# Performance work log

Measured on AMD Instinct MI355X. Metric: run time of the kernel, lower is better.

Reference implementation:

```python
import numpy as np
import jax
import jax.numpy as jnp
from jax import lax


D_MODEL = 1024
BATCH = 8
SEQ = 2048
DEPTH = 2

HEAD_DIM = 64
A_HEADS = D_MODEL // (4 * HEAD_DIM)
IDX_HEADS = 4
IDX_DIM = 64
DSA_TOPK = 256
B_HEADS = D_MODEL // (2 * HEAD_DIM)
B_WIDTH = B_HEADS * HEAD_DIM
DECAY_LORA = 64
AAA_LORA = 64
GATE_LORA = 128
GN_EPS = 64e-5
C_HEADS = D_MODEL // (4 * HEAD_DIM)
CMP_LEN = 32
CMP_STRIDE = 16
CMP_HID = 256
SEL_LEN = 64
SEL_TOPN = 16
WIN = 512
Q_BLOCK = 128
ROPE_THETA = 10000.0
NORM_EPS = 1e-6
NEG = -1e30
MIX_WIDTH = A_HEADS * HEAD_DIM + B_WIDTH + C_HEADS * HEAD_DIM
A_COLS = (A_HEADS * HEAD_DIM, HEAD_DIM, HEAD_DIM, IDX_HEADS * IDX_DIM, IDX_DIM, IDX_HEADS)
B_COLS = (B_WIDTH, B_WIDTH, B_WIDTH, DECAY_LORA, AAA_LORA, GATE_LORA)
C_COLS = (C_HEADS * HEAD_DIM, 6 * HEAD_DIM, 3 * C_HEADS)
IN_COLS = sum(A_COLS) + sum(B_COLS) + sum(C_COLS)
FFN_HIDDEN = ((8 * D_MODEL // 3 + 255) // 256) * 256


def rms_norm(x, g, eps=NORM_EPS):
    xf = x.astype(jnp.float32)
    y = xf * lax.rsqrt(jnp.mean(xf * xf, axis=-1, keepdims=True) + eps)
    return (y * g.astype(jnp.float32)).astype(x.dtype)


def rope(x, pos):
    half = x.shape[-1] // 2
    inv = ROPE_THETA ** (-jnp.arange(half, dtype=jnp.float32) / half)
    ang = pos.astype(jnp.float32)[..., None] * inv
    cos, sin = jnp.cos(ang), jnp.sin(ang)
    xf = x.astype(jnp.float32)
    x1, x2 = xf[..., :half], xf[..., half:]
    return jnp.concatenate([x1 * cos - x2 * sin, x2 * cos + x1 * sin], axis=-1).astype(x.dtype)


def split_cols(z, sizes):
    return jnp.split(z, np.cumsum(sizes)[:-1].tolist(), axis=-1)


def attend(q, k, v, valid):
    s = jnp.einsum('bqhd,bqkd->bqhk', q, k, preferred_element_type=jnp.float32) * HEAD_DIM ** -0.5
    s = jnp.where(valid[:, :, None, :], s, -jnp.inf)
    p = jax.nn.softmax(s, axis=-1).astype(v.dtype)
    return jnp.einsum('bqhk,bqkd->bqhd', p, v)


def dsa_mixer(q, k, v, iq, ik, iw, q_g, k_g):
    B, T = q.shape[:2]
    pos = jnp.arange(T)
    q = rope(rms_norm(q, q_g), pos[:, None])
    k = rope(rms_norm(k, k_g), pos)
    iq = rope(iq, pos[:, None]).astype(jnp.float32)
    ik = rope(ik, pos).astype(jnp.float32)
    iw = iw.astype(jnp.float32)
    topk = min(DSA_TOPK, T // 4)

    def block(i):
        t0 = i * Q_BLOCK
        tq = t0 + jnp.arange(Q_BLOCK)
        qb = lax.dynamic_slice_in_dim(q, t0, Q_BLOCK, axis=1)
        iqb = lax.dynamic_slice_in_dim(iq, t0, Q_BLOCK, axis=1)
        iwb = lax.dynamic_slice_in_dim(iw, t0, Q_BLOCK, axis=1)
        score = jnp.einsum('bqh,bqhs->bqs', iwb,
                           jax.nn.relu(jnp.einsum('bqhd,bsd->bqhs', iqb, ik)))
        score = jnp.where(pos[None, None, :] <= tq[None, :, None], score, -jnp.inf)
        _, idx = lax.top_k(score, topk)
        ks = jax.vmap(lambda kb, ib: kb[ib])(k, idx)
        vs = jax.vmap(lambda vb, ib: vb[ib])(v, idx)
        return attend(qb, ks, vs, idx <= tq[None, :, None])

    o = lax.map(block, jnp.arange(T // Q_BLOCK))
    return jnp.moveaxis(o, 0, 1).reshape(B, T, A_HEADS * HEAD_DIM)


def rwkv7_mixer(zb, mu, w0, w2, a0, a2, g2, k_k, k_a, r_k, ln_w, ln_b):
    B, T, _ = zb.shape
    f32 = jnp.float32
    z_prev = jnp.pad(zb, ((0, 0), (1, 0), (0, 0)))[:, :-1]
    z = zb + (z_prev - zb) * mu
    r, k, v, wd, ad, gd = split_cols(z, B_COLS)
    w_log = -jax.nn.softplus(-(w0 + jnp.tanh(wd) @ w2).astype(f32)) - 0.5
    decay = jnp.exp(-jnp.exp(w_log))
    a = jax.nn.sigmoid((a0 + ad @ a2).astype(f32))
    g = jax.nn.sigmoid(gd) @ g2
    hs = lambda t: t.reshape(B, T, B_HEADS, HEAD_DIM)
    kk = hs((k * k_k).astype(f32))
    kk = kk / jnp.maximum(jnp.linalg.norm(kk, axis=-1, keepdims=True), 1e-12)
    k = hs(k.astype(f32) * (1.0 + (a - 1.0) * k_a))
    r, v, a, decay = hs(r.astype(f32)), hs(v.astype(f32)), hs(a), hs(decay)

    def step(S, inp):
        r_t, w_t, k_t, v_t, kk_t, a_t = inp
        sa = jnp.einsum('bhij,bhj->bhi', S, kk_t)
        S = (S * w_t[:, :, None, :] - sa[..., None] * (kk_t * a_t)[:, :, None, :]
             + v_t[..., None] * k_t[:, :, None, :])
        return S, jnp.einsum('bhij,bhj->bhi', S, r_t)

    xs = tuple(jnp.moveaxis(t, 1, 0) for t in (r, decay, k, v, kk, a))
    S0 = jnp.zeros((B, B_HEADS, HEAD_DIM, HEAD_DIM), f32)
    _, y = lax.scan(step, S0, xs)
    y = jnp.moveaxis(y, 0, 1)
    mean = jnp.mean(y, axis=-1, keepdims=True)
    var = jnp.mean((y - mean) ** 2, axis=-1, keepdims=True)
    y = ((y - mean) * lax.rsqrt(var + GN_EPS)).reshape(B, T, B_WIDTH) * ln_w + ln_b
    bonus = jnp.sum(r * k * r_k, axis=-1, keepdims=True) * v
    y = (y + bonus.reshape(B, T, B_WIDTH)) * g
    return y.astype(zb.dtype)


def nsa_mixer(q, kc, vc, ks, vs, kw, vw, gates, q_g, k_g, pe, w1, w2):
    B, T = q.shape[:2]
    f32 = jnp.float32
    pos = jnp.arange(T)
    scale = HEAD_DIM ** -0.5
    q = rope(rms_norm(q, q_g), pos[:, None])
    n_cmp = (T - CMP_LEN) // CMP_STRIDE + 1
    starts = np.arange(n_cmp) * CMP_STRIDE
    end_pos = starts + CMP_LEN - 1
    blk_idx = starts[:, None] + np.arange(CMP_LEN)[None, :]

    def compress(x, j):
        blk = x[:, blk_idx] + pe[j]
        h = jax.nn.gelu(blk.reshape(B, n_cmp, CMP_LEN * HEAD_DIM) @ w1[j])
        return h @ w2[j]

    k_cmp = rope(rms_norm(compress(kc, 0), k_g), jnp.asarray(end_pos))
    v_cmp = compress(vc, 1)
    s = jnp.einsum('bthd,bnd->bhtn', q, k_cmp, preferred_element_type=f32) * scale
    cmp_valid = jnp.asarray(end_pos)[None, :] <= pos[:, None]
    p = jax.nn.softmax(jnp.where(cmp_valid, s, NEG), axis=-1) * cmp_valid
    o_cmp = jnp.einsum('bhtn,bnd->bthd', p.astype(vc.dtype), v_cmp)
    n_blk = T // SEL_LEN
    sel_start = np.arange(n_blk) * SEL_LEN
    overlap = ((starts[:, None] <= sel_start[None, :] + SEL_LEN - 1)
               & (end_pos[:, None] >= sel_start[None, :])).astype(np.float32)
    imp = jnp.einsum('bhtn,nj->btj', p, jnp.asarray(overlap))
    blk = jnp.arange(n_blk)
    cur = pos // SEL_LEN
    admissible = blk[None, :] * SEL_LEN <= pos[:, None]
    forced = (blk[None, :] == 0) | (blk[None, :] == cur[:, None]) | (blk[None, :] == cur[:, None] - 1)
    imp = jnp.where(admissible, jnp.where(forced, jnp.inf, imp), -jnp.inf)
    top_n = min(SEL_TOPN, n_blk)
    _, sel = lax.top_k(imp, top_n)
    ks = rope(rms_norm(ks, k_g), pos)
    kw = rope(rms_norm(kw, k_g), pos)
    ks_blk = ks.reshape(B, n_blk, SEL_LEN, HEAD_DIM)
    vs_blk = vs.reshape(B, n_blk, SEL_LEN, HEAD_DIM)
    kw_pad = jnp.pad(kw, ((0, 0), (WIN, 0), (0, 0)))
    vw_pad = jnp.pad(vw, ((0, 0), (WIN, 0), (0, 0)))
    in_blk = jnp.arange(SEL_LEN)

    def block(i):
        t0 = i * Q_BLOCK
        tq = t0 + jnp.arange(Q_BLOCK)
        qb = lax.dynamic_slice_in_dim(q, t0, Q_BLOCK, axis=1)
        selb = lax.dynamic_slice_in_dim(sel, t0, Q_BLOCK, axis=1)
        kg = jax.vmap(lambda kb, ib: kb[ib])(ks_blk, selb).reshape(B, Q_BLOCK, top_n * SEL_LEN, HEAD_DIM)
        vg = jax.vmap(lambda vb, ib: vb[ib])(vs_blk, selb).reshape(B, Q_BLOCK, top_n * SEL_LEN, HEAD_DIM)
        kpos = (selb[..., None] * SEL_LEN + in_blk).reshape(B, Q_BLOCK, top_n * SEL_LEN)
        o_slc = attend(qb, kg, vg, kpos <= tq[None, :, None])
        kwb = lax.dynamic_slice_in_dim(kw_pad, t0, WIN + Q_BLOCK, axis=1)
        vwb = lax.dynamic_slice_in_dim(vw_pad, t0, WIN + Q_BLOCK, axis=1)
        wpos = t0 - WIN + jnp.arange(WIN + Q_BLOCK)
        wvalid = ((wpos[None, :] <= tq[:, None]) & (wpos[None, :] > tq[:, None] - WIN)
                  & (wpos[None, :] >= 0))
        sw = jnp.einsum('bqhd,bkd->bqhk', qb, kwb, preferred_element_type=f32) * scale
        sw = jnp.where(wvalid[None, :, None, :], sw, -jnp.inf)
        o_win = jnp.einsum('bqhk,bkd->bqhd', jax.nn.softmax(sw, axis=-1).astype(vwb.dtype), vwb)
        return o_slc, o_win

    o_slc, o_win = lax.map(block, jnp.arange(T // Q_BLOCK))
    unblock = lambda o: jnp.moveaxis(o, 0, 1).reshape(B, T, C_HEADS, HEAD_DIM)
    g = jax.nn.sigmoid(gates.astype(f32)).reshape(B, T, C_HEADS, 3)
    o = g[..., 0:1] * o_cmp + g[..., 1:2] * unblock(o_slc) + g[..., 2:3] * unblock(o_win)
    return o.reshape(B, T, C_HEADS * HEAD_DIM).astype(q.dtype)


def setup_inputs(seed: int = 0) -> dict:
    key = jax.random.key(seed)
    ks = iter(jax.random.split(key, 32))
    nrm = lambda shape, s: jax.random.normal(next(ks), shape, jnp.float32) * s
    L, D = DEPTH, D_MODEL
    return {
        'x': nrm((BATCH, SEQ, D), 1.0),
        'c': nrm((BATCH, D), 1.0),
        'ada_w': nrm((L, D, 6 * D), 0.5 * D ** -0.5),
        'ada_b': nrm((L, 6 * D), 0.01),
        'norm1_g': 1.0 + nrm((L, D), 0.02),
        'w_in': nrm((L, D, IN_COLS), D ** -0.5),
        'dsa_q_g': 1.0 + nrm((L, HEAD_DIM), 0.02),
        'dsa_k_g': 1.0 + nrm((L, HEAD_DIM), 0.02),
        'rwkv_mu': jax.random.uniform(next(ks), (L, sum(B_COLS)), jnp.float32),
        'rwkv_w0': nrm((L, B_WIDTH), 0.5),
        'rwkv_w2': nrm((L, DECAY_LORA, B_WIDTH), DECAY_LORA ** -0.5),
        'rwkv_a0': nrm((L, B_WIDTH), 0.1),
        'rwkv_a2': nrm((L, AAA_LORA, B_WIDTH), AAA_LORA ** -0.5),
        'rwkv_g2': nrm((L, GATE_LORA, B_WIDTH), GATE_LORA ** -0.5),
        'rwkv_k_k': 0.85 + nrm((L, B_WIDTH), 0.05),
        'rwkv_k_a': 1.0 + nrm((L, B_WIDTH), 0.05),
        'rwkv_r_k': nrm((L, B_HEADS, HEAD_DIM), 0.1),
        'rwkv_ln_w': 1.0 + nrm((L, B_WIDTH), 0.02),
        'rwkv_ln_b': nrm((L, B_WIDTH), 0.01),
        'nsa_q_g': 1.0 + nrm((L, HEAD_DIM), 0.02),
        'nsa_k_g': 1.0 + nrm((L, HEAD_DIM), 0.02),
        'nsa_pe': nrm((L, 2, CMP_LEN, HEAD_DIM), 0.02),
        'nsa_w1': nrm((L, 2, CMP_LEN * HEAD_DIM, CMP_HID), (CMP_LEN * HEAD_DIM) ** -0.5),
        'nsa_w2': nrm((L, 2, CMP_HID, HEAD_DIM), CMP_HID ** -0.5),
        'w_out': nrm((L, MIX_WIDTH, D), MIX_WIDTH ** -0.5),
        'norm2_g': 1.0 + nrm((L, D), 0.02),
        'ffn_wi': nrm((L, D, 2 * FFN_HIDDEN), D ** -0.5),
# ... rest of the reference not shown
```

## Files before the change

### kernel.hip

```cpp
#include <hip/hip_runtime.h>
#include <hip/hip_cooperative_groups.h>
#include <cstdio>
#include <cstdint>
namespace cg = cooperative_groups;

typedef _Float16 h16;
typedef _Float16 half8 __attribute__((ext_vector_type(8)));
typedef _Float16 half4 __attribute__((ext_vector_type(4)));
typedef float f32x4 __attribute__((ext_vector_type(4)));
typedef float f32x16 __attribute__((ext_vector_type(16)));
#define LAS __attribute__((address_space(3)))
#define DI __device__ __forceinline__

constexpr int D = 1024, NB = 8, T = 2048, M = NB * T, FF = 2816, DEPTH = 2;
constexpr int ZC = 3328;
constexpr int C_QA = 0, C_KA = 256, C_VA = 320, C_IQ = 384, C_IK = 640, C_IW = 704;
constexpr int C_R = 768, C_K = 1280, C_V = 1792, C_WD = 2304;
constexpr int C_QC = 2560, C_KC = 2816, C_VC = 2880, C_KS = 2944, C_VS = 3008, C_KW = 3072, C_VW = 3136, C_GC = 3200;
constexpr int NTHREADS = 512;
constexpr int LDS_BYTES = 139264;

constexpr size_t MiB = 1u << 20;
constexpr size_t WS_CTL = 0;
constexpr size_t WS_PTRS = 60 * 1024;
// ... 317 lines not shown
    }
}

constexpr int SCS = 2056;
DI unsigned sortable(float v) { if (v == 0.f) v = 0.f; const unsigned u = __builtin_bit_cast(unsigned, v); return (u & 0x80000000u) ? ~u : (u | 0x80000000u); }
DI void dsa_select_item(const Ctx& c, int item) {
    const int b = item >> 7, t0 = (item & 127) * 16; const int lane = c.lane, w = c.wave;
    unsigned* dmask = c.W<unsigned>(WS_DMASK);
    if (t0 < 256) {
        for (int e = c.tid; e < 16 * 64; e += NTHREADS) { const int qi = e >> 6, wd = e & 63, t = t0 + qi; const int nb = t + 1 - 32 * wd;
            dmask[(size_t)(b * T + t) * 64 + wd] = nb <= 0 ? 0u : (nb >= 32 ? 0xFFFFFFFFu : ((1u << nb) - 1u)); }
        return;
    }
    float* sc = (float*)c.lds;
    const h16* Z = c.W<h16>(WS_Z); const h16* IK = c.W<h16>(WS_IK) + (size_t)b * T * 64;
    const int r = lane & 31, hf = lane >> 5, hd = r & 3;
    half8 qf[2][4]; float iw[2];
    _Pragma("unroll") for (int cb = 0; cb < 2; ++cb) { const int mq = b * T + t0 + 8 * cb + (r >> 2); const h16* zq = Z + (size_t)mq * ZC;
        _Pragma("unroll") for (int ks = 0; ks < 4; ++ks) qf[cb][ks] = *(const half8*)(zq + C_IQ + hd * 64 + 16 * ks + 8 * hf);
        iw[cb] = (float)zq[C_IW + hd]; }
    const int ntile = (t0 + 15) / 32 + 1;
    for (int kt = w; kt < ntile; kt += 8) {
        const h16* kr = IK + (size_t)(32 * kt + r) * 64 + 8 * hf;
        f32x16 s0 = {}, s1 = {};
        _Pragma("unroll") for (int ks = 0; ks < 4; ++ks) { const half8 kf = *(const half8*)(kr + 16 * ks); s0 = MFMA32(kf, qf[0][ks], s0); s1 = MFMA32(kf, qf[1][ks], s1); }
        _Pragma("unroll") for (int i = 0; i < 16; ++i) { const int key = 32 * kt + crow(i, hf);
            const float v0 = quad_sum(iw[0] * fmaxf(s0[i], 0.f)), v1 = quad_sum(iw[1] * fmaxf(s1[i], 0.f));
            if (hd == 0) { sc[(r >> 2) * SCS + key] = v0; sc[(8 + (r >> 2)) * SCS + key] = v1; } }
    }
    __syncthreads();
    _Pragma("unroll") for (int qq = 0; qq < 2; ++qq) {
        const int qi = 2 * w + qq, t = t0 + qi; unsigned u[32];
        _Pragma("unroll") for (int i = 0; i < 32; ++i) { const int key = 64 * i + lane; u[i] = key <= t ? sortable(sc[qi * SCS + key]) : 0u; }
        unsigned thr = 0u; bool exact = false;
        for (int bit = 31; bit >= 0; --bit) { const unsigned cand = thr | (1u << bit); int cnt = 0;
            _Pragma("unroll") for (int i = 0; i < 32; ++i) cnt += __popcll(__ballot(u[i] >= cand));
            if (cnt >= 256) { thr = cand; if (cnt == 256) { exact = true; break; } } }
        int need = 0;
        if (!exact) { int cg_ = 0; _Pragma("unroll") for (int i = 0; i < 32; ++i) cg_ += __popcll(__ballot(u[i] > thr)); need = 256 - cg_; }
        unsigned long long mine = 0ull; int run = 0;
        _Pragma("unroll") for (int i = 0; i < 32; ++i) { bool sel;
            if (exact) sel = u[i] >= thr;
            else { const bool eq = (u[i] == thr); const unsigned long long be = __ballot(eq); const int pre = run + __popcll(be & ((1ull << lane) - 1ull)); sel = (u[i] > thr) || (eq && pre < need); run += __popcll(be); }
            const unsigned long long bs = __ballot(sel); if (lane == i) mine = bs; }
        if (lane < 32) *(unsigned long long*)(dmask + (size_t)(b * T + t) * 64 + 2 * lane) = mine;
    }
}

struct Flash { f32x16 o0, o1; float mx, l; DI void init() { _Pragma("unroll") for (int i = 0; i < 16; ++i) { o0[i] = 0.f; o1[i] = 0.f; } mx = -1e30f; l = 0.f; } };
template <class VF>
DI void flash_tile(Flash& f, const half8 (&qf)[4], const h16* Kb, const h16* Vt, int ldv, int key0, int lane, VF valid) {
    const int r = lane & 31, hf = lane >> 5;
    const h16* kr = Kb + (size_t)(key0 + r) * 64 + 8 * hf;
    f32x16 s = {};
    _Pragma("unroll") for (int ks = 0; ks < 4; ++ks) { const half8 kf = *(const half8*)(kr + 16 * ks); s = MFMA32(kf, qf[ks], s); }
    float tmax = -1e30f;
    _Pragma("unroll") for (int i = 0; i < 16; ++i) { s[i] = valid(i) ? s[i] : -1e30f; tmax = fmaxf(tmax, s[i]); }
    tmax = fmaxf(tmax, __shfl_xor(tmax, 32));
    const float mnew = fmaxf(f.mx, tmax), alpha = __expf(f.mx - mnew);
    float psum = 0.f;
    _Pragma("unroll") for (int i = 0; i < 16; ++i) { const float p = s[i] > -1e29f ? __expf(s[i] - mnew) : 0.f; s[i] = p; psum += p; }
    f.l = f.l * alpha + psum; f.mx = mnew;
    _Pragma("unroll") for (int i = 0; i < 16; ++i) { f.o0[i] *= alpha; f.o1[i] *= alpha; }
    _Pragma("unroll") for (int st = 0; st < 2; ++st) { half8 pf; _Pragma("unroll") for (int j = 0; j < 8; ++j) pf[j] = (h16)s[8 * st + j];
        const h16* vp0 = Vt + (size_t)r * ldv + key0 + 16 * st + 4 * hf; const h16* vp1 = vp0 + (size_t)32 * ldv;
        const half4 a0 = *(const half4*)vp0, b0 = *(const half4*)(vp0 + 8), a1 = *(const half4*)vp1, b1 = *(const half4*)(vp1 + 8);
        const half8 v0 = __builtin_shufflevector(a0, b0, 0, 1, 2, 3, 4, 5, 6, 7), v1 = __builtin_shufflevector(a1, b1, 0, 1, 2, 3, 4, 5, 6, 7);
        f.o0 = MFMA32(v0, pf, f.o0); f.o1 = MFMA32(v1, pf, f.o1); }
}
DI void store_o(h16* dst  , const f32x16& o0, const f32x16& o1, int hf) {
    _Pragma("unroll") for (int g = 0; g < 4; ++g) { half4 a, b; _Pragma("unroll") for (int j = 0; j < 4; ++j) { a[j] = (h16)o0[4 * g + j]; b[j] = (h16)o1[4 * g + j]; }
        *(half4*)(dst + 8 * g + 4 * hf) = a; *(half4*)(dst + 32 + 8 * g + 4 * hf) = b; }
}
DI void dsa_attn_wave(const Ctx& c, int b, int t0) {
    const int lane = c.lane, r = lane & 31, hf = lane >> 5, hd = r & 3, t = t0 + (r >> 2), m = b * T + t;
    const h16* zq = c.W<h16>(WS_Z) + (size_t)m * ZC + C_QA + hd * 64 + 8 * hf;
    half8 qf[4]; _Pragma("unroll") for (int ks = 0; ks < 4; ++ks) qf[ks] = *(const half8*)(zq + 16 * ks);
    const h16* Kb = c.W<h16>(WS_KA) + (size_t)b * T * 64; const h16* Vt = c.W<h16>(WS_VAT) + (size_t)b * 64 * T;
    const unsigned* mrow = c.W<unsigned>(WS_DMASK) + (size_t)m * 64;
    Flash f; f.init();
    const int ntile = (t0 + 7) / 32 + 1;
    for (int kt = 0; kt < ntile; ++kt) { const unsigned word = mrow[kt]; if (__ballot(word != 0u) == 0ull) continue;
        flash_tile(f, qf, Kb, Vt, T, 32 * kt, lane, [&](int i) { return ((word >> crow(i, hf)) & 1u) != 0u; }); }
    const float lt = f.l + __shfl_xor(f.l, 32), inv = rcpf_(lt);
    _Pragma("unroll") for (int i = 0; i < 16; ++i) { f.o0[i] *= inv; f.o1[i] *= inv; }
    store_o(c.W<h16>(WS_ACT) + (size_t)m * D + hd * 64, f.o0, f.o1, hf);
}
DI void nsa_attn_wave(const Ctx& c, int b, int t0) {
    const int lane = c.lane, w = c.wave, r = lane & 31, hf = lane >> 5, hd = r & 3, qi = r >> 2, t = t0 + qi, m = b * T + t;
    const h16* zrow = c.W<h16>(WS_Z) + (size_t)m * ZC;
    half8 qf[4]; _Pragma("unroll") for (int ks = 0; ks < 4; ++ks) qf[ks] = *(const half8*)(zrow + C_QC + hd * 64 + 8 * hf + 16 * ks);
    const float g0 = sigmoidf_((float)zrow[C_GC + hd * 3 + 0]), g1 = sigmoidf_((float)zrow[C_GC + hd * 3 + 1]), g2 = sigmoidf_((float)zrow[C_GC + hd * 3 + 2]);
    float* GS = (float*)(c.lds + w * 4096); float* LA = GS + 256; float* IMPF = GS + 512; unsigned* SELM = (unsigned*)(GS + 768);
    f32x16 a0, a1;
    {
        const h16* Kc = c.W<h16>(WS_KCMP) + (size_t)b * 128 * 64; const h16* Vc = c.W<h16>(WS_VCMPT) + (size_t)b * 64 * 128;
        const int nmax = t >= 31 ? ((t - 31) >> 4) : -1;
        f32x16 s[4]; float mxv = -1e30f;
        _Pragma("unroll") for (int tl = 0; tl < 4; ++tl) { const h16* kr = Kc + (size_t)(32 * tl + r) * 64 + 8 * hf; f32x16 a = {};
            _Pragma("unroll") for (int ks = 0; ks < 4; ++ks) { const half8 kf = *(const half8*)(kr + 16 * ks); a = MFMA32(kf, qf[ks], a); }
            _Pragma("unroll") for (int i = 0; i < 16; ++i) { const int n = 32 * tl + crow(i, hf); a[i] = n <= nmax ? a[i] : -1e30f; mxv = fmaxf(mxv, a[i]); }
            s[tl] = a; }
        mxv = fmaxf(mxv, __shfl_xor(mxv, 32));
        float sum = 0.f;
        _Pragma("unroll") for (int tl = 0; tl < 4; ++tl) _Pragma("unroll") for (int i = 0; i < 16; ++i) { const float p = s[tl][i] > -1e29f ? __expf(s[tl][i] - mxv) : 0.f; s[tl][i] = p; sum += p; }
        sum += __shfl_xor(sum, 32);
        const float inv = sum > 0.f ? rcpf_(sum) : 0.f;
        f32x16 o0 = {}, o1 = {};
        _Pragma("unroll") for (int tl = 0; tl < 4; ++tl) { _Pragma("unroll") for (int i = 0; i < 16; ++i) s[tl][i] *= inv;
            _Pragma("unroll") for (int st = 0; st < 2; ++st) { half8 pf; _Pragma("unroll") for (int j = 0; j < 8; ++j) pf[j] = (h16)s[tl][8 * st + j];
                const h16* vp0 = Vc + (size_t)r * 128 + 32 * tl + 16 * st + 4 * hf; const h16* vp1 = vp0 + 32 * 128;
                const half4 x0 = *(const half4*)vp0, y0 = *(const half4*)(vp0 + 8), x1 = *(const half4*)vp1, y1 = *(const half4*)(vp1 + 8);
                o0 = MFMA32(__builtin_shufflevector(x0, y0, 0, 1, 2, 3, 4, 5, 6, 7), pf, o0); o1 = MFMA32(__builtin_shufflevector(x1, y1, 0, 1, 2, 3, 4, 5, 6, 7), pf, o1); } }
        _Pragma("unroll") for (int i = 0; i < 16; ++i) { a0[i] = g0 * o0[i]; a1[i] = g0 * o1[i]; }
        _Pragma("unroll") for (int tl = 0; tl < 4; ++tl) _Pragma("unroll") for (int g = 0; g < 4; ++g) { const int G = 8 * tl + 2 * g + hf;
            const float gs = quad_sum((s[tl][4 * g] + s[tl][4 * g + 1]) + (s[tl][4 * g + 2] + s[tl][4 * g + 3])); const float la = quad_sum(s[tl][4 * g + 3]);
            if (hd == 0) { GS[qi * 32 + G] = gs; LA[qi * 32 + G] = la; } }
        WSYNC();
        _Pragma("unroll") for (int it = 0; it < 4; ++it) { const int q = (lane >> 5) + 2 * it, j = lane & 31, tq = t0 + q, cur = tq >> 6;
            const float imp = GS[q * 32 + j] + (j > 0 ? LA[q * 32 + j - 1] : 0.f);
            const bool adm = (j * 64 <= tq), forced = (j == 0) || (j == cur) || (j == cur - 1);
            IMPF[q * 32 + j] = adm ? (forced ? __builtin_inff() : imp) : -__builtin_inff(); }
        WSYNC();
        _Pragma("unroll") for (int it = 0; it < 4; ++it) { const int q = (lane >> 5) + 2 * it, j = lane & 31; const float mv = IMPF[q * 32 + j]; int rank = 0;
            _Pragma("unroll") for (int jj = 0; jj < 32; ++jj) { const float ov = IMPF[q * 32 + jj]; rank += (ov > mv || (ov == mv && jj < j)) ? 1 : 0; }
            const unsigned long long bs = __ballot(rank < 16);
            if (lane == 0) { SELM[2 * it] = (unsigned)bs; SELM[2 * it + 1] = (unsigned)(bs >> 32); } }
        WSYNC();
    }
    const unsigned selmask = SELM[qi];
    WSYNC();
    {
        const h16* Kb = c.W<h16>(WS_KS) + (size_t)b * T * 64; const h16* Vt = c.W<h16>(WS_VST) + (size_t)b * 64 * T;
        Flash f; f.init();
        const int ntile = (t0 + 7) / 32 + 1;
        for (int kt = 0; kt < ntile; ++kt) { const bool bit = ((selmask >> (kt >> 1)) & 1u) != 0u; if (__ballot(bit) == 0ull) continue;
            const int key0 = 32 * kt; flash_tile(f, qf, Kb, Vt, T, key0, lane, [&](int i) { return bit && (key0 + crow(i, hf) <= t); }); }
        const float lt = f.l + __shfl_xor(f.l, 32), sc = g1 * rcpf_(lt);
        _Pragma("unroll") for (int i = 0; i < 16; ++i) { a0[i] += sc * f.o0[i]; a1[i] += sc * f.o1[i]; }
    }
    {
        const h16* Kb = c.W<h16>(WS_KW) + (size_t)b * T * 64; const h16* Vt = c.W<h16>(WS_VWT) + (size_t)b * 64 * T;
        Flash f; f.init();
        const int lo = (t0 - 511 > 0 ? t0 - 511 : 0) >> 5, hiT = (t0 + 7) >> 5;
        for (int kt = lo; kt <= hiT; ++kt) { const int key0 = 32 * kt;
            flash_tile(f, qf, Kb, Vt, T, key0, lane, [&](int i) { const int key = key0 + crow(i, hf); return key <= t && key > t - 512; }); }
        const float lt = f.l + __shfl_xor(f.l, 32), sc = g2 * rcpf_(lt);
        _Pragma("unroll") for (int i = 0; i < 16; ++i) { a0[i] += sc * f.o0[i]; a1[i] += sc * f.o1[i]; }
    }
    store_o(c.W<h16>(WS_ACT) + (size_t)m * D + 768 + hd * 64, a0, a1, hf);
}

DI void rwkv_item(const Ctx& c, int l, int item) {
    const int b = item >> 3, h = item & 7; const int tid = c.tid, lane = c.lane, w = c.wave;
    float* kkL = (float*)c.lds; float* wL = kkL + 2048; float* kpL = wL + 2048; float* bbL = kpL + 2048; float* rrL = bbL + 2048; float* vvL = rrL + 2048; float* yL = vvL + 2048;
    const h16* Z = c.W<h16>(WS_Z); const h16* DEC = c.W<h16>(WS_DEC); const h16* AA = c.W<h16>(WS_A); const h16* GG = c.W<h16>(WS_G); h16* MIX = c.W<h16>(WS_ACT);
    const float* mu = c.inl(I_MU, l, 1792); const float* k_k = c.inl(I_KK, l, 512); const float* k_a = c.inl(I_KA, l, 512); const float* r_k = c.inl(I_RK, l, 512);
    const float* ln_w = c.inl(I_LNW, l, 512); const float* ln_b = c.inl(I_LNB, l, 512);
    const int s_ = tid >> 4, ch = (tid & 15) * 4, col = h * 64 + ch;
    float mur[4], muk[4], muv[4], kkc[4], kac[4], rkc[4], lw[4], lb[4];
    _Pragma("unroll") for (int q = 0; q < 4; ++q) { mur[q] = mu[col + q]; muk[q] = mu[512 + col + q]; muv[q] = mu[1024 + col + q]; kkc[q] = k_k[col + q]; kac[q] = k_a[col + q]; rkc[q] = r_k[col + q]; lw[q] = ln_w[col + q]; lb[q] = ln_b[col + q]; }
    const int rl = lane >> 3, cc = lane & 7, irow = 8 * w + rl, j0 = 8 * cc;
    float S[8]; _Pragma("unroll") for (int q = 0; q < 8; ++q) S[q] = 0.f;
    for (int chunk = 0; chunk < 64; ++chunk) {
        const int tt0 = chunk * 32; const int m = b * T + tt0 + s_;
        __syncthreads();
        {
            const h16* zr = Z + (size_t)m * ZC; const bool hasp = (tt0 + s_) > 0;
            const half4 r4 = *(const half4*)(zr + C_R + col), k4 = *(const half4*)(zr + C_K + col), v4 = *(const half4*)(zr + C_V + col);
            half4 rp = {0, 0, 0, 0}, kp_ = {0, 0, 0, 0}, vp = {0, 0, 0, 0};
            if (hasp) { rp = *(const half4*)(zr - ZC + C_R + col); kp_ = *(const half4*)(zr - ZC + C_K + col); vp = *(const half4*)(zr - ZC + C_V + col); }
            const half4 d4 = *(const half4*)(DEC + (size_t)m * 512 + col), a4 = *(const half4*)(AA + (size_t)m * 512 + col);
            float rr[4], kx[4], vv[4], kr[4]; float ss = 0.f;
            _Pragma("unroll") for (int q = 0; q < 4; ++q) { const float r0 = (float)r4[q], k0 = (float)k4[q], v0 = (float)v4[q];
                rr[q] = r0 + ((float)rp[q] - r0) * mur[q]; kx[q] = k0 + ((float)kp_[q] - k0) * muk[q]; vv[q] = v0 + ((float)vp[q] - v0) * muv[q];
                kr[q] = kx[q] * kkc[q]; ss += kr[q] * kr[q]; }
            ss = red16(ss); const float inrm = rcpf_(fmaxf(__builtin_amdgcn_sqrtf(ss), 1e-12f));
            f32x4 o_kk, o_w, o_kp, o_bb, o_r, o_v;
            _Pragma("unroll") for (int q = 0; q < 4; ++q) { const float a = (float)a4[q]; const float kk = kr[q] * inrm;
                o_kk[q] = kk; o_w[q] = (float)d4[q]; o_kp[q] = kx[q] * (1.f + (a - 1.f) * kac[q]); o_bb[q] = kk * a; o_r[q] = rr[q]; o_v[q] = vv[q]; }
            *(f32x4*)(kkL + s_ * 64 + ch) = o_kk; *(f32x4*)(wL + s_ * 64 + ch) = o_w; *(f32x4*)(kpL + s_ * 64 + ch) = o_kp;
            *(f32x4*)(bbL + s_ * 64 + ch) = o_bb; *(f32x4*)(rrL + s_ * 64 + ch) = o_r; *(f32x4*)(vvL + s_ * 64 + ch) = o_v;
        }
        __syncthreads();
#pragma unroll 4
        for (int s = 0; s < 32; ++s) {
            const f32x4 ka = *(const f32x4*)(kkL + s * 64 + j0), kb = *(const f32x4*)(kkL + s * 64 + j0 + 4);
            const f32x4 wa = *(const f32x4*)(wL + s * 64 + j0), wb = *(const f32x4*)(wL + s * 64 + j0 + 4);
            const f32x4 pa = *(const f32x4*)(kpL + s * 64 + j0), pb = *(const f32x4*)(kpL + s * 64 + j0 + 4);
            const f32x4 ba = *(const f32x4*)(bbL + s * 64 + j0), bb = *(const f32x4*)(bbL + s * 64 + j0 + 4);
            const f32x4 ra = *(const f32x4*)(rrL + s * 64 + j0), rb = *(const f32x4*)(rrL + s * 64 + j0 + 4);
            const float vv = vvL[s * 64 + irow];
            float sa = 0.f, sb = 0.f;
            _Pragma("unroll") for (int q = 0; q < 4; ++q) { sa += S[q] * ka[q]; sb += S[4 + q] * kb[q]; }
            sa = red8(sa + sb);
            float ya = 0.f, yb = 0.f;
            _Pragma("unroll") for (int q = 0; q < 4; ++q) { S[q] = S[q] * wa[q] + (vv * pa[q] - sa * ba[q]); S[4 + q] = S[4 + q] * wb[q] + (vv * pb[q] - sa * bb[q]); ya += S[q] * ra[q]; yb += S[4 + q] * rb[q]; }
            const float y = red8(ya + yb);
            if (cc == 0) yL[s * 64 + irow] = y;
        }
        __syncthreads();
        {
            const f32x4 y4 = *(const f32x4*)(yL + s_ * 64 + ch); const f32x4 r4 = *(const f32x4*)(rrL + s_ * 64 + ch), p4 = *(const f32x4*)(kpL + s_ * 64 + ch), v4 = *(const f32x4*)(vvL + s_ * 64 + ch);
            const float mean = red16((y4[0] + y4[1]) + (y4[2] + y4[3])) * (1.f / 64.f);
            float vs = 0.f, bs = 0.f; _Pragma("unroll") for (int q = 0; q < 4; ++q) { const float d = y4[q] - mean; vs += d * d; bs += r4[q] * p4[q] * rkc[q]; }
            const float rstd = rsqf_(red16(vs) * (1.f / 64.f) + 64e-5f); bs = red16(bs);
            const half4 g4 = *(const half4*)(GG + (size_t)m * 512 + col); half4 o;
            _Pragma("unroll") for (int q = 0; q < 4; ++q) o[q] = (h16)((((y4[q] - mean) * rstd * lw[q] + lb[q]) + bs * v4[q]) * (float)g4[q]);
            *(half4*)(MIX + (size_t)m * D + 256 + col) = o;
        }
    }
}

DI void phase_cmp2(const Ctx& c, int l) {
    const h16* HID = c.W<h16>(WS_HID); const float* w2 = c.inl(I_NW2, l, 2 * 256 * 64); const float* nkg = c.inl(I_NKG, l, 64);
    const int lane = c.lane; const bool hi = lane >= 32; const float inv = powf(10000.f, -(float)(lane & 31) * (1.f / 32.f));
    for (int it = c.gw; it < 2 * 1024; it += c.ngw) { const int j = it >> 10, rrow = it & 1023, b = rrow >> 7, n = rrow & 127;
        float acc = 0.f;
        if (n < 127) { const h16* hr = HID + ((size_t)j * 1024 + rrow) * 256; const float* wj = w2 + (size_t)j * 256 * 64;
            for (int k = 0; k < 256; k += 8) { const half8 hv = *(const half8*)(hr + k); _Pragma("unroll") for (int q = 0; q < 8; ++q) acc += (float)hv[q] * wj[(k + q) * 64 + lane]; } }
        if (j == 0) { const float ss = wave_sum(acc * acc); float y = acc * rsqf_(ss * (1.f / 64.f) + 1e-6f) * nkg[lane];
            const float ang = (float)(16 * n + 31) * inv; const float cs = cosf(ang), sn = sinf(ang); const float o = __shfl_xor(y, 32); y = hi ? y * cs + o * sn : y * cs - o * sn;
            c.W<h16>(WS_KCMP)[((size_t)b * 128 + n) * 64 + lane] = (h16)(n < 127 ? y : 0.f); }
        else c.W<h16>(WS_VCMPT)[((size_t)b * 64 + lane) * 128 + n] = (h16)acc; }
}

__global__ void __launch_bounds__(NTHREADS) fwd_kernel(Params p) {
    extern __shared__ __attribute__((aligned(16))) char lds[];
    cg::grid_group grid = cg::this_grid();
    Ctx c; c.out = p.out; c.ws = p.ws; c.lds = lds; c.ctl = (unsigned*)(p.ws + WS_CTL);
    c.wave = __builtin_amdgcn_readfirstlane(threadIdx.x >> 6); c.lane = lane_id(); c.tid = c.wave * 64 + c.lane; c.gw = blockIdx.x * 8 + c.wave; c.ngw = gridDim.x * 8;
    if (c.tid < 28) ((const float**)(p.ws + WS_PTRS))[c.tid] = p.in[c.tid];
    unsigned* xbar = c.ctl + 4096;
    if (c.tid == 0) { s_xb[0] = 0u; s_xb[1] = 0u; (void)xb_add(&xbar[XB_XCNT(xb_xcc_id())], 1u); }
    __threadfence(); __syncthreads();
#define GSYNC() do { xcd_barrier(c.ctl + 4096, c.tid); PH(); } while (0)
    h16* ACT = c.W<h16>(WS_ACT); h16* Z = c.W<h16>(WS_Z);

#define PH() do { c.ws = launder_ptr(c.ws); c.out = launder_ptr(c.out); c.lane = lane_id(); asm volatile("" : "+v"(c.lane)); c.tid = c.wave * 64 + c.lane; c.gw = blockIdx.x * 8 + c.wave; } while (0)
    phase_mod(c);
#pragma unroll 1
    for (int l = 0; l < DEPTH; ++l) {
        const float* mod_l = c.W<float>(WS_MOD) + (size_t)l * 8 * 6144;
        PH(); convert_weights(c, l);
        PH(); phase_cbias(c, l);
        if (l == 0) grid.sync();
        PH();
        phase_norm(c, l == 0 ? c.inp(I_X) : c.out, c.inl(I_N1G, l, D), mod_l, 0, 1024);
        GSYNC();
        phase_gemm(c, ACT, D, c.W<h16>(WS_WIN), D, D, 64, 13, EpiZ{Z, ZC});
        GSYNC();
        phase_prep(c, l);
        GSYNC();
        {
            unsigned* ctr = c.ctl + 16 * (2 * l);
            for (;;) { const int it = next_item(ctr, c.tid); if (it >= 8 + 384 + 1024) break; PH();
                if (it < 8) { const int j = it >> 2, pm = it & 3;
                    gemm_unit(c.tid, c.W<h16>(j ? WS_VC : WS_KC), 1024, c.W<h16>(WS_W1) + (size_t)j * 256 * 2048, 2048, 2048, pm * 256, 0, (h16*)lds, EpiCmp{c.W<h16>(WS_HID) + (size_t)j * 1024 * 256, c.W<float>(WS_CBIAS) + j * 256}); }
                else if (it < 392) { const int u = it - 8, pm = u / 6, pn = u % 6;
                    gemm_unit(c.tid, c.W<h16>(WS_L16), 256, c.W<h16>(WS_WL), 256, 256, pm * 256, pn * 256, (h16*)lds, EpiLora{c.W<h16>(WS_DEC), c.W<h16>(WS_A), c.W<h16>(WS_G), c.inl(I_W0, l, 512), c.inl(I_A0, l, 512)}); }
                else dsa_select_item(c, 1023 - (it - 392)); }
        }
        GSYNC();
        phase_cmp2(c, l);
        GSYNC();
        {
            unsigned* ctr = c.ctl + 16 * (2 * l + 1);
            for (;;) { const int it = next_item(ctr, c.tid); if (it >= 64 + 512) break; PH();
                if (it < 64) rwkv_item(c, l, it);
                else { const int a = it - 64; const int kind = a >> 8, idx = 255 - (a & 255); const int b = idx & 7, qb = idx >> 3; const int t0 = qb * 64 + c.wave * 8;
                    if (kind == 0) nsa_attn_wave(c, b, t0); else dsa_attn_wave(c, b, t0); } }
        }
        GSYNC();
        phase_gemm(c, ACT, D, c.W<h16>(WS_WOUT), D, D, 64, 4, EpiRes{l == 0 ? c.inp(I_X) : c.out, c.out, mod_l + 2048});
        GSYNC();
        phase_norm(c, c.out, c.inl(I_N2G, l, D), mod_l, 3072, 4096);
        GSYNC();
        phase_gemm(c, ACT, D, c.W<h16>(WS_WI), D, D, 64, 22, EpiSwiglu{Z});
        GSYNC();
        phase_gemm(c, Z, FF, c.W<h16>(WS_WO), FF, FF, 64, 4, EpiRes{c.out, c.out, mod_l + 5120});
        GSYNC();
    }
}

extern "C" void kernel_launch(void* const* d_in, const int* in_sizes, int n_in, void* d_out, int out_size, void* d_ws, size_t ws_size, hipStream_t stream) {
    static int grid_blocks = 0;
    if (grid_blocks == 0) {
        if (n_in != 28 || ws_size < WS_END) { fprintf(stderr, "kernel_launch: unexpected n_in %d / ws %zu\n", n_in, ws_size); grid_blocks = -1; return; }
        int dev = 0, cus = 0, per_cu = 0;
        hipGetDevice(&dev); hipDeviceGetAttribute(&cus, hipDeviceAttributeMultiprocessorCount, dev);
        hipFuncSetAttribute((const void*)fwd_kernel, hipFuncAttributeMaxDynamicSharedMemorySize, LDS_BYTES);
        hipOccupancyMaxActiveBlocksPerMultiprocessor(&per_cu, (const void*)fwd_kernel, NTHREADS, LDS_BYTES);
        if (per_cu < 1) { fprintf(stderr, "kernel_launch: occupancy query says %d blocks/CU\n", per_cu); per_cu = 1; }
        grid_blocks = cus * 1;
    }
    if (grid_blocks < 0) return;
    hipMemsetAsync((char*)d_ws + WS_CTL, 0, 64 * 1024, stream);
    Params p{};
    for (int i = 0; i < 28; ++i) p.in[i] = (const float*)d_in[i];
    p.out = (float*)d_out; p.ws = (unsigned char*)d_ws;
    void* args[] = {&p};
    hipError_t e = hipLaunchCooperativeKernel((const void*)fwd_kernel, dim3(grid_blocks), dim3(NTHREADS), args, LDS_BYTES, stream);
    if (e != hipSuccess) fprintf(stderr, "cooperative launch failed: %s (grid %d)\n", hipGetErrorString(e), grid_blocks);
}
```

Before: 3.303 ms.

## Warp-specialize RWKV scan with double-buffered LDS staging and two rows per lane

The RWKV recurrence is split between two wave groups. Waves 0-3 run the sequential state scan, with each lane now holding two state rows. Waves 4-7 load and preprocess the next chunk into a double-buffered LDS region and finish the previous chunk's group-norm and output at the same time. This replaces three barrier-separated phases per chunk with one barrier and overlaps global loads with the scan. The cost is halving the threads working on the serial recurrence and using more LDS: 14 buffers of 2048 floats, within the existing LDS budget.

```diff
diff --git a/kernel.hip b/kernel.hip
--- a/kernel.hip
+++ b/kernel.hip
@@ -493,63 +493,79 @@
 }
 
 DI void rwkv_item(const Ctx& c, int l, int item) {
-    const int b = item >> 3, h = item & 7; const int tid = c.tid, lane = c.lane, w = c.wave;
-    float* kkL = (float*)c.lds; float* wL = kkL + 2048; float* kpL = wL + 2048; float* bbL = kpL + 2048; float* rrL = bbL + 2048; float* vvL = rrL + 2048; float* yL = vvL + 2048;
+    const int b = item >> 3, h = item & 7; const int lane = c.lane, w = c.wave;
+    float* base = (float*)c.lds;
     const h16* Z = c.W<h16>(WS_Z); const h16* DEC = c.W<h16>(WS_DEC); const h16* AA = c.W<h16>(WS_A); const h16* GG = c.W<h16>(WS_G); h16* MIX = c.W<h16>(WS_ACT);
     const float* mu = c.inl(I_MU, l, 1792); const float* k_k = c.inl(I_KK, l, 512); const float* k_a = c.inl(I_KA, l, 512); const float* r_k = c.inl(I_RK, l, 512);
     const float* ln_w = c.inl(I_LNW, l, 512); const float* ln_b = c.inl(I_LNB, l, 512);
-    const int s_ = tid >> 4, ch = (tid & 15) * 4, col = h * 64 + ch;
-    float mur[4], muk[4], muv[4], kkc[4], kac[4], rkc[4], lw[4], lb[4];
-    _Pragma("unroll") for (int q = 0; q < 4; ++q) { mur[q] = mu[col + q]; muk[q] = mu[512 + col + q]; muv[q] = mu[1024 + col + q]; kkc[q] = k_k[col + q]; kac[q] = k_a[col + q]; rkc[q] = r_k[col + q]; lw[q] = ln_w[col + q]; lb[q] = ln_b[col + q]; }
-    const int rl = lane >> 3, cc = lane & 7, irow = 8 * w + rl, j0 = 8 * cc;
-    float S[8]; _Pragma("unroll") for (int q = 0; q < 8; ++q) S[q] = 0.f;
-    for (int chunk = 0; chunk < 64; ++chunk) {
-        const int tt0 = chunk * 32; const int m = b * T + tt0 + s_;
-        __syncthreads();
-        {
-            const h16* zr = Z + (size_t)m * ZC; const bool hasp = (tt0 + s_) > 0;
-            const half4 r4 = *(const half4*)(zr + C_R + col), k4 = *(const half4*)(zr + C_K + col), v4 = *(const half4*)(zr + C_V + col);
-            half4 rp = {0, 0, 0, 0}, kp_ = {0, 0, 0, 0}, vp = {0, 0, 0, 0};
-            if (hasp) { rp = *(const half4*)(zr - ZC + C_R + col); kp_ = *(const half4*)(zr - ZC + C_K + col); vp = *(const half4*)(zr - ZC + C_V + col); }
-            const half4 d4 = *(const half4*)(DEC + (size_t)m * 512 + col), a4 = *(const half4*)(AA + (size_t)m * 512 + col);
-            float rr[4], kx[4], vv[4], kr[4]; float ss = 0.f;
-            _Pragma("unroll") for (int q = 0; q < 4; ++q) { const float r0 = (float)r4[q], k0 = (float)k4[q], v0 = (float)v4[q];
-                rr[q] = r0 + ((float)rp[q] - r0) * mur[q]; kx[q] = k0 + ((float)kp_[q] - k0) * muk[q]; vv[q] = v0 + ((float)vp[q] - v0) * muv[q];
-                kr[q] = kx[q] * kkc[q]; ss += kr[q] * kr[q]; }
-            ss = red16(ss); const float inrm = rcpf_(fmaxf(__builtin_amdgcn_sqrtf(ss), 1e-12f));
-            f32x4 o_kk, o_w, o_kp, o_bb, o_r, o_v;
-            _Pragma("unroll") for (int q = 0; q < 4; ++q) { const float a = (float)a4[q]; const float kk = kr[q] * inrm;
-                o_kk[q] = kk; o_w[q] = (float)d4[q]; o_kp[q] = kx[q] * (1.f + (a - 1.f) * kac[q]); o_bb[q] = kk * a; o_r[q] = rr[q]; o_v[q] = vv[q]; }
-            *(f32x4*)(kkL + s_ * 64 + ch) = o_kk; *(f32x4*)(wL + s_ * 64 + ch) = o_w; *(f32x4*)(kpL + s_ * 64 + ch) = o_kp;
-            *(f32x4*)(bbL + s_ * 64 + ch) = o_bb; *(f32x4*)(rrL + s_ * 64 + ch) = o_r; *(f32x4*)(vvL + s_ * 64 + ch) = o_v;
+    const int t2 = (w & 3) * 64 + lane; const int s_ = t2 >> 3, ch = (t2 & 7) * 8, col = h * 64 + ch;
+    const int rl = lane >> 3, cc = lane & 7, i0 = 16 * (w & 3) + 2 * rl, j0 = 8 * cc;
+    float S0[8], S1[8];
+    _Pragma("unroll") for (int q = 0; q < 8; ++q) { S0[q] = 0.f; S1[q] = 0.f; }
+    auto stage = [&](int chunk) {
+        float* bf = base + (chunk & 1) * 6 * 2048; const int tt = chunk * 32 + s_; const int m = b * T + tt;
+        const h16* zr = Z + (size_t)m * ZC;
+        const half8 r8 = *(const half8*)(zr + C_R + col), k8 = *(const half8*)(zr + C_K + col), v8 = *(const half8*)(zr + C_V + col);
+        half8 rp = {0, 0, 0, 0, 0, 0, 0, 0}, kp_ = rp, vp = rp;
+        if (tt > 0) { rp = *(const half8*)(zr - ZC + C_R + col); kp_ = *(const half8*)(zr - ZC + C_K + col); vp = *(const half8*)(zr - ZC + C_V + col); }
+        const half8 d8 = *(const half8*)(DEC + (size_t)m * 512 + col), a8 = *(const half8*)(AA + (size_t)m * 512 + col);
+        float rr[8], kx[8], vv[8], kr[8]; float ss = 0.f;
+        _Pragma("unroll") for (int q = 0; q < 8; ++q) { const float r0 = (float)r8[q], k0 = (float)k8[q], v0 = (float)v8[q];
+            rr[q] = r0 + ((float)rp[q] - r0) * mu[col + q]; kx[q] = k0 + ((float)kp_[q] - k0) * mu[512 + col + q]; vv[q] = v0 + ((float)vp[q] - v0) * mu[1024 + col + q];
+            kr[q] = kx[q] * k_k[col + q]; ss += kr[q] * kr[q]; }
+        ss = red8(ss); const float inrm = rcpf_(fmaxf(__builtin_amdgcn_sqrtf(ss), 1e-12f));
+        _Pragma("unroll") for (int hq = 0; hq < 2; ++hq) { f32x4 o_kk, o_w, o_kp, o_bb, o_r, o_v;
+            _Pragma("unroll") for (int q = 0; q < 4; ++q) { const int e = 4 * hq + q; const float a = (float)a8[e]; const float kk = kr[e] * inrm;
+                o_kk[q] = kk; o_w[q] = (float)d8[e]; o_kp[q] = kx[e] * (1.f + (a - 1.f) * k_a[col + e]); o_bb[q] = kk * a; o_r[q] = rr[e]; o_v[q] = vv[e]; }
+            const int o = s_ * 64 + ch + 4 * hq;
+            *(f32x4*)(bf + o) = o_kk; *(f32x4*)(bf + 2048 + o) = o_w; *(f32x4*)(bf + 4096 + o) = o_kp; *(f32x4*)(bf + 6144 + o) = o_bb; *(f32x4*)(bf + 8192 + o) = o_r; *(f32x4*)(bf + 10240 + o) = o_v; }
+    };
+    auto finish = [&](int chunk) {
+        const float* bf = base + (chunk & 1) * 6 * 2048; const float* yb = base + 12 * 2048 + (chunk & 1) * 2048; const int m = b * T + chunk * 32 + s_;
+        float y[8], rv[8], pv[8], vv[8]; float sum = 0.f, bs = 0.f;
+        _Pragma("unroll") for (int hq = 0; hq < 2; ++hq) { const int o = s_ * 64 + ch + 4 * hq; const f32x4 y4 = *(const f32x4*)(yb + o), r4 = *(const f32x4*)(bf + 8192 + o), p4 = *(const f32x4*)(bf + 4096 + o), v4 = *(const f32x4*)(bf + 10240 + o);
+            _Pragma("unroll") for (int q = 0; q < 4; ++q) { y[4 * hq + q] = y4[q]; rv[4 * hq + q] = r4[q]; pv[4 * hq + q] = p4[q]; vv[4 * hq + q] = v4[q]; } }
+        _Pragma("unroll") for (int q = 0; q < 8; ++q) { sum += y[q]; bs += rv[q] * pv[q] * r_k[col + q]; }
+        const float mean = red8(sum) * (1.f / 64.f); bs = red8(bs);
+        float vs = 0.f; _Pragma("unroll") for (int q = 0; q < 8; ++q) { const float d = y[q] - mean; vs += d * d; }
+        const float rstd = rsqf_(red8(vs) * (1.f / 64.f) + 64e-5f);
+        const half8 g8 = *(const half8*)(GG + (size_t)m * 512 + col); half8 o;
+        _Pragma("unroll") for (int q = 0; q < 8; ++q) o[q] = (h16)((((y[q] - mean) * rstd * ln_w[col + q] + ln_b[col + q]) + bs * vv[q]) * (float)g8[q]);
+        *(half8*)(MIX + (size_t)m * D + 256 + col) = o;
+    };
+    __syncthreads();
+    if (w >= 4) stage(0);
+    __syncthreads();
+    for (int i = 0; i <= 64; ++i) {
+        if (w < 4) {
+            if (i < 64) {
+                const float* bf = base + (i & 1) * 6 * 2048; float* yb = base + 12 * 2048 + (i & 1) * 2048;
+#pragma unroll 2
+                for (int s = 0; s < 32; ++s) {
+                    const float* p = bf + s * 64 + j0;
+                    const f32x4 ka = *(const f32x4*)(p), kb = *(const f32x4*)(p + 4);
+                    const f32x4 wa = *(const f32x4*)(p + 2048), wb = *(const f32x4*)(p + 2048 + 4);
+                    const f32x4 pa = *(const f32x4*)(p + 4096), pb = *(const f32x4*)(p + 4096 + 4);
+                    const f32x4 ba = *(const f32x4*)(p + 6144), bb = *(const f32x4*)(p + 6144 + 4);
+                    const f32x4 ra = *(const f32x4*)(p + 8192), rb = *(const f32x4*)(p + 8192 + 4);
+                    const float v0 = bf[10240 + s * 64 + i0], v1 = bf[10240 + s * 64 + i0 + 1];
+                    float sa0 = 0.f, sb0 = 0.f, sa1 = 0.f, sb1 = 0.f;
+                    _Pragma("unroll") for (int q = 0; q < 4; ++q) { sa0 += S0[q] * ka[q]; sb0 += S0[4 + q] * kb[q]; sa1 += S1[q] * ka[q]; sb1 += S1[4 + q] * kb[q]; }
+                    sa0 = red8(sa0 + sb0); sa1 = red8(sa1 + sb1);
+                    float ya0 = 0.f, yb0 = 0.f, ya1 = 0.f, yb1 = 0.f;
+                    _Pragma("unroll") for (int q = 0; q < 4; ++q) {
+                        S0[q] = S0[q] * wa[q] + (v0 * pa[q] - sa0 * ba[q]); S0[4 + q] = S0[4 + q] * wb[q] + (v0 * pb[q] - sa0 * bb[q]);
+                        S1[q] = S1[q] * wa[q] + (v1 * pa[q] - sa1 * ba[q]); S1[4 + q] = S1[4 + q] * wb[q] + (v1 * pb[q] - sa1 * bb[q]);
+                        ya0 += S0[q] * ra[q]; yb0 += S0[4 + q] * rb[q]; ya1 += S1[q] * ra[q]; yb1 += S1[4 + q] * rb[q]; }
+                    const float y0 = red8(ya0 + yb0), y1 = red8(ya1 + yb1);
+                    if (cc == 0) { yb[s * 64 + i0] = y0; yb[s * 64 + i0 + 1] = y1; }
+                }
+            }
+        } else {
+            if (i > 0) finish(i - 1);
+            if (i + 1 < 64) stage(i + 1);
         }
         __syncthreads();
-#pragma unroll 4
-        for (int s = 0; s < 32; ++s) {
-            const f32x4 ka = *(const f32x4*)(kkL + s * 64 + j0), kb = *(const f32x4*)(kkL + s * 64 + j0 + 4);
-            const f32x4 wa = *(const f32x4*)(wL + s * 64 + j0), wb = *(const f32x4*)(wL + s * 64 + j0 + 4);
-            const f32x4 pa = *(const f32x4*)(kpL + s * 64 + j0), pb = *(const f32x4*)(kpL + s * 64 + j0 + 4);
-            const f32x4 ba = *(const f32x4*)(bbL + s * 64 + j0), bb = *(const f32x4*)(bbL + s * 64 + j0 + 4);
-            const f32x4 ra = *(const f32x4*)(rrL + s * 64 + j0), rb = *(const f32x4*)(rrL + s * 64 + j0 + 4);
-            const float vv = vvL[s * 64 + irow];
-            float sa = 0.f, sb = 0.f;
-            _Pragma("unroll") for (int q = 0; q < 4; ++q) { sa += S[q] * ka[q]; sb += S[4 + q] * kb[q]; }
-            sa = red8(sa + sb);
-            float ya = 0.f, yb = 0.f;
-            _Pragma("unroll") for (int q = 0; q < 4; ++q) { S[q] = S[q] * wa[q] + (vv * pa[q] - sa * ba[q]); S[4 + q] = S[4 + q] * wb[q] + (vv * pb[q] - sa * bb[q]); ya += S[q] * ra[q]; yb += S[4 + q] * rb[q]; }
-            const float y = red8(ya + yb);
-            if (cc == 0) yL[s * 64 + irow] = y;
-        }
-        __syncthreads();
-        {
-            const f32x4 y4 = *(const f32x4*)(yL + s_ * 64 + ch); const f32x4 r4 = *(const f32x4*)(rrL + s_ * 64 + ch), p4 = *(const f32x4*)(kpL + s_ * 64 + ch), v4 = *(const f32x4*)(vvL + s_ * 64 + ch);
-            const float mean = red16((y4[0] + y4[1]) + (y4[2] + y4[3])) * (1.f / 64.f);
-            float vs = 0.f, bs = 0.f; _Pragma("unroll") for (int q = 0; q < 4; ++q) { const float d = y4[q] - mean; vs += d * d; bs += r4[q] * p4[q] * rkc[q]; }
-            const float rstd = rsqf_(red16(vs) * (1.f / 64.f) + 64e-5f); bs = red16(bs);
-            const half4 g4 = *(const half4*)(GG + (size_t)m * 512 + col); half4 o;
-            _Pragma("unroll") for (int q = 0; q < 4; ++q) o[q] = (h16)((((y4[q] - mean) * rstd * lw[q] + lb[q]) + bs * v4[q]) * (float)g4[q]);
-            *(half4*)(MIX + (size_t)m * D + 256 + col) = o;
-        }
     }
 }
 
```

Result: faster. 3.104 ms (-6.0%).
